# Performance work log

Measured on AMD Instinct MI355X. Metric: run time of the kernel, lower is better.

## Reference

```python
import math
import jax, jax.numpy as jnp
from jax import lax
import numpy as np

D_MODEL = 1024
BATCH = 8
SEQ = 4096
DEPTH = 4

GRID_W = 64
CTX_LEN = 256
EPS = 1e-6

MLA_HEADS = 4
MLA_Q_LORA = 256
MLA_KV_LORA = 128
MLA_NOPE = 128
MLA_ROPE = 64
MLA_V = 128
MLA_WIDTH = MLA_HEADS * MLA_V
MLA_SCALE = (MLA_NOPE + MLA_ROPE) ** -0.5
ROPE_BASE = 10000.0
Q_BLOCK = 128

CM_GROUPS = 4
CM_WIDTH = 256
CM_GROUP_DIM = CM_WIDTH // CM_GROUPS
CM_CHUNK = 128

SSD_WIDTH = 256
SSD_HEAD_DIM = 64
SSD_HEADS = SSD_WIDTH // SSD_HEAD_DIM
SSD_GROUPS = 2
SSD_STATE = 128
SSD_CONV = 3
SSD_CHUNK = 128
SSD_CONV_DIM = SSD_WIDTH + 2 * SSD_GROUPS * SSD_STATE

MIX_WIDTH = MLA_WIDTH + CM_WIDTH + SSD_WIDTH
D_FF = 4 * D_MODEL

IN_PARTS = [MLA_Q_LORA, MLA_KV_LORA, MLA_ROPE, 2 * CM_WIDTH, SSD_WIDTH, SSD_CONV_DIM, 2 * SSD_HEADS]
IN_WIDTH = sum(IN_PARTS)
IN_SPLIT_IDX = [int(i) for i in np.cumsum(IN_PARTS)[:-1]]


def rmsnorm(x, g):
    xf = x.astype(jnp.float32)
    y = xf * lax.rsqrt(jnp.mean(xf * xf, axis=-1, keepdims=True) + EPS)
    return (y * g.astype(jnp.float32)).astype(x.dtype)


def layernorm(x, g):
    xf = x.astype(jnp.float32)
    mu = jnp.mean(xf, axis=-1, keepdims=True)
    var = jnp.mean(jnp.square(xf - mu), axis=-1, keepdims=True)
    return ((xf - mu) * lax.rsqrt(var + EPS) * g.astype(jnp.float32)).astype(x.dtype)


def modulate(h, shift, scale):
    return h * (1 + scale) + shift


def split_projection(p):
    return jnp.split(p, IN_SPLIT_IDX, axis=-1)


def axial_rope_angles(n_tokens):
    rows_n = n_tokens // GRID_W
    row = jnp.repeat(jnp.arange(rows_n, dtype=jnp.float32), GRID_W)
    col = jnp.tile(jnp.arange(GRID_W, dtype=jnp.float32), rows_n)
    axis_dim = MLA_ROPE // 2
    inv_freq = ROPE_BASE ** (-jnp.arange(0, axis_dim, 2, dtype=jnp.float32) / axis_dim)
    return row[:, None] * inv_freq, col[:, None] * inv_freq


def rotate_half(x, ang):
    x1, x2 = jnp.split(x, 2, axis=-1)
    cos = jnp.cos(ang)[None, :, None, :].astype(x.dtype)
    sin = jnp.sin(ang)[None, :, None, :].astype(x.dtype)
    return jnp.concatenate([x1 * cos - x2 * sin, x1 * sin + x2 * cos], axis=-1)


def apply_axial_rope(x, ang_row, ang_col):
    xr, xc = jnp.split(x, 2, axis=-1)
    return jnp.concatenate([rotate_half(xr, ang_row), rotate_half(xc, ang_col)], axis=-1)


def mla_q(x_q, g_q, w_uq):
    b, l, _ = x_q.shape
    q = (rmsnorm(x_q, g_q) @ w_uq).reshape(b, l, MLA_HEADS, MLA_NOPE + MLA_ROPE)
    return q[..., :MLA_NOPE], q[..., MLA_NOPE:]


def mla_kv(x_kv, x_kr, g_kv, w_ukv):
    b, l, _ = x_kv.shape
    kv = (rmsnorm(x_kv, g_kv) @ w_ukv).reshape(b, l, MLA_HEADS, MLA_NOPE + MLA_V)
    return kv[..., :MLA_NOPE], x_kr[:, :, None, :], kv[..., MLA_NOPE:]


def join_heads(nope, rope):
    rope = jnp.broadcast_to(rope, nope.shape[:-1] + (MLA_ROPE,))
    return jnp.concatenate([nope, rope], axis=-1)


def softmax_attend(q, k, v):
    s = jnp.einsum('bqhd,bkhd->bhqk', q, k).astype(jnp.float32) * MLA_SCALE
    p = jax.nn.softmax(s, axis=-1).astype(v.dtype)
    return jnp.einsum('bhqk,bkhd->bqhd', p, v)


def blocked_attention(q, k, v):
    b, l, h, d = q.shape
    nb = l // Q_BLOCK
    qb = q.reshape(b, nb, Q_BLOCK, h, d).transpose(1, 0, 2, 3, 4)
    o = lax.map(lambda blk: softmax_attend(blk, k, v), qb)
    return o.transpose(1, 0, 2, 3, 4).reshape(b, l, h * v.shape[-1])


def chunk_token_mlp(x_cm, g_norm, w_s, b_s):
    b, l, _ = x_cm.shape
    u, v = jnp.split(jax.nn.gelu(x_cm), 2, axis=-1)
    v = layernorm(v, g_norm).reshape(b, l // CM_CHUNK, CM_CHUNK, CM_GROUPS, CM_GROUP_DIM)
    v = jnp.einsum('gts,bcsgd->bctgd', w_s, v) + b_s.T[:, :, None]
    return u * v.reshape(b, l, CM_WIDTH)


def depthwise_conv(x, w, bias):
    ch = x.shape[-1]
    y = lax.conv_general_dilated(x, w[:, None, :], window_strides=(1,),
                                 padding=[(SSD_CONV // 2, SSD_CONV // 2)],
                                 dimension_numbers=('NWC', 'WIO', 'NWC'),
                                 feature_group_count=ch)
    return y + bias


def segsum(a):
    t = a.shape[-1]
    x = jnp.broadcast_to(a[..., None], a.shape + (t,))
    x = jnp.where(jnp.tril(jnp.ones((t, t), dtype=bool), -1), x, 0.0)
    xs = jnp.cumsum(x, axis=-2)
    return jnp.where(jnp.tril(jnp.ones((t, t), dtype=bool), 0), xs, -jnp.inf)


def ssd_chunked_scan(x, a, bm, cm, init_state, want_y):
    b, l, h, p = x.shape
    nc = l // SSD_CHUNK
    x = x.reshape(b, nc, SSD_CHUNK, h, p)
    bm = bm.reshape(b, nc, SSD_CHUNK, h, -1)
    cm = cm.reshape(b, nc, SSD_CHUNK, h, -1)
    a = a.reshape(b, nc, SSD_CHUNK, h).transpose(0, 3, 1, 2)
    a_cum = jnp.cumsum(a, axis=-1)
    decay_to_end = jnp.exp(a_cum[..., -1:] - a_cum).transpose(0, 2, 3, 1)[..., None]
    chunk_states = jnp.einsum('bclhn,bclhp->bchpn', bm * decay_to_end, x)
    states = jnp.concatenate([init_state[:, None], chunk_states], axis=1)
    chunk_decay = jnp.exp(segsum(jnp.pad(a_cum[..., -1], ((0, 0), (0, 0), (1, 0)))))
    states = jnp.einsum('bhzc,bchpn->bzhpn', chunk_decay, states)
    final_state = states[:, -1]
    if not want_y:
        return None, final_state
    scores = jnp.einsum('bclhn,bcshn->bhcls', cm, bm) * jnp.exp(segsum(a))
    y_diag = jnp.einsum('bhcls,bcshp->bclhp', scores, x)
    decay_from_start = jnp.exp(a_cum).transpose(0, 2, 3, 1)[..., None]
    y_off = jnp.einsum('bclhn,bchpn->bclhp', cm * decay_from_start, states[:, :-1])
    return (y_diag + y_off).reshape(b, l, h, p), final_state


def flip_seq(t, rev):
    return jnp.flip(t, axis=1) if rev else t


def ssd_mixer(z, xbc, dt_raw, conv_w, conv_b, dt_bias, a_log, d_skip, g_norm, init_states, want_y):
    b, l, _ = xbc.shape
    f32 = jnp.float32
    xbc = jax.nn.silu(depthwise_conv(xbc, conv_w, conv_b)).astype(f32)
    xs, bm, cm = jnp.split(xbc, [SSD_WIDTH, SSD_WIDTH + SSD_GROUPS * SSD_STATE], axis=-1)
    xs = xs.reshape(b, l, SSD_HEADS, SSD_HEAD_DIM)
    rep = SSD_HEADS // SSD_GROUPS
    bm = jnp.repeat(bm.reshape(b, l, SSD_GROUPS, SSD_STATE), rep, axis=2)
    cm = jnp.repeat(cm.reshape(b, l, SSD_GROUPS, SSD_STATE), rep, axis=2)
    dt = jax.nn.softplus(dt_raw.astype(f32).reshape(b, l, 2, SSD_HEADS) + dt_bias.astype(f32))
    a = -jnp.exp(a_log.astype(f32))
    d = d_skip.astype(f32)
    ys, finals = [], []
    for direction in range(2):
        rev = direction == 1
        dt_d = flip_seq(dt[:, :, direction], rev)
        x_d = flip_seq(xs, rev)
        y_d, fin = ssd_chunked_scan(x_d * dt_d[..., None], dt_d * a[direction],
                                    flip_seq(bm, rev), flip_seq(cm, rev),
                                    init_states[direction].astype(f32), want_y)
        finals.append(fin)
        if want_y:
            ys.append(flip_seq(y_d, rev) + d[direction][:, None] * xs)
    final_states = jnp.stack(finals)
    if not want_y:
        return None, final_states
    y = (ys[0] + ys[1]).reshape(b, l, SSD_WIDTH).astype(z.dtype)
    return rmsnorm(y * jax.nn.silu(z), g_norm), final_states


def sq_relu_mlp(h, w1, w2):
    return jnp.square(jax.nn.relu(h @ w1)) @ w2


def setup_inputs(seed: int = 0) -> dict:
    key = jax.random.key(seed)
    ks = jax.random.split(key, 32)
    f32 = jnp.float32

    def nrm(k, shape, scale):
        return jax.random.normal(k, shape, f32) * scale

    def gain(k, shape):
        return 1.0 + 0.05 * jax.random.normal(k, shape, f32)

    dt0 = jnp.exp(jax.random.uniform(ks[20], (DEPTH, 2, SSD_HEADS), f32, math.log(1e-3), math.log(1e-1)))
    return {
        'x': nrm(ks[0], (BATCH, SEQ, D_MODEL), 1.0),
        'c': nrm(ks[1], (BATCH, D_MODEL), 1.0),
        'ctx': nrm(ks[2], (BATCH, CTX_LEN, D_MODEL), 1.0),
        'c_ctx': nrm(ks[3], (D_MODEL,), 1.0),
        'w_ada': nrm(ks[4], (DEPTH, D_MODEL, 6 * D_MODEL), 0.5 * D_MODEL ** -0.5),
        'b_ada': nrm(ks[5], (DEPTH, 6 * D_MODEL), 0.02),
        'g_pre_mix': gain(ks[6], (DEPTH, D_MODEL)),
        'g_post_mix': gain(ks[7], (DEPTH, D_MODEL)),
        'g_pre_ff': gain(ks[8], (DEPTH, D_MODEL)),
        'g_post_ff': gain(ks[9], (DEPTH, D_MODEL)),
        'w_in': nrm(ks[10], (DEPTH, D_MODEL, IN_WIDTH), D_MODEL ** -0.5),
        'g_q': gain(ks[11], (DEPTH, MLA_Q_LORA)),
        'w_uq': nrm(ks[12], (DEPTH, MLA_Q_LORA, MLA_HEADS * (MLA_NOPE + MLA_ROPE)), MLA_Q_LORA ** -0.5),
        'g_kv': gain(ks[13], (DEPTH, MLA_KV_LORA)),
        'w_ukv': nrm(ks[14], (DEPTH, MLA_KV_LORA, MLA_HEADS * (MLA_NOPE + MLA_V)), MLA_KV_LORA ** -0.5),
        'cm_norm_g': gain(ks[15], (DEPTH, CM_WIDTH)),
        'cm_w_s': nrm(ks[16], (DEPTH, CM_GROUPS, CM_CHUNK, CM_CHUNK), CM_CHUNK ** -0.5),
        'cm_b_s': 1.0 + nrm(ks[17], (DEPTH, CM_GROUPS, CM_CHUNK), 0.02),
        'ssd_conv_w': nrm(ks[18], (DEPTH, SSD_CONV, SSD_CONV_DIM), SSD_CONV ** -0.5),
        'ssd_conv_b': nrm(ks[19], (DEPTH, SSD_CONV_DIM), 0.02),
        'ssd_dt_bias': dt0 + jnp.log(-jnp.expm1(-dt0)),
        'ssd_a_log': jnp.log(jax.random.uniform(ks[21], (DEPTH, 2, SSD_HEADS), f32, 1.0, 16.0)),
        'ssd_d': gain(ks[22], (DEPTH, 2, SSD_HEADS)),
        'ssd_norm_g': gain(ks[23], (DEPTH, SSD_WIDTH)),
        'w_out': nrm(ks[24], (DEPTH, MIX_WIDTH, D_MODEL), MIX_WIDTH ** -0.5),
        'w_ff1': nrm(ks[25], (DEPTH, D_MODEL, D_FF), D_MODEL ** -0.5),
        'w_ff2': nrm(ks[26], (DEPTH, D_FF, D_MODEL), D_FF ** -0.5),
    }


def reference(x, c, ctx, c_ctx, w_ada, b_ada, g_pre_mix, g_post_mix, g_pre_ff, g_post_ff,
              w_in, g_q, w_uq, g_kv, w_ukv, cm_norm_g, cm_w_s, cm_b_s,
              ssd_conv_w, ssd_conv_b, ssd_dt_bias, ssd_a_log, ssd_d, ssd_norm_g,
              w_out, w_ff1, w_ff2):
    b, n_lat, _ = x.shape
    n_ctx = ctx.shape[1]
    ang_row, ang_col = axial_rope_angles(n_lat)
# ... rest of the reference not shown
```

## Files before the change

### kernel.hip

```cpp
#include <hip/hip_runtime.h>
#include <hip/hip_cooperative_groups.h>
#include <cstdio>
namespace cg = cooperative_groups;

#define DI __device__ __forceinline__
typedef unsigned short u16;
using bf16x8 = __attribute__((ext_vector_type(8))) short;
using s16x4 = __attribute__((ext_vector_type(4))) short;
using f32x16 = __attribute__((ext_vector_type(16))) float;
using u32x4 = __attribute__((ext_vector_type(4))) unsigned;
using u32x2 = __attribute__((ext_vector_type(2))) unsigned;
using f32x4 = __attribute__((ext_vector_type(4))) float;
typedef __bf16 bf2_t __attribute__((ext_vector_type(2)));
typedef float f2_t __attribute__((ext_vector_type(2)));
#define MFMA(a, b, c) __builtin_amdgcn_mfma_f32_32x32x16_bf16((a), (b), (c), 0, 0, 0)

constexpr int NB = 8, SEQ = 4096, CTX = 256, SP = 4352, T = NB * SP, D = 1024, DFF = 4096;
constexpr int NIN = 1992, NINP = 2048, NCH = 34, DEPTH = 4;
constexpr int NTHR = 512;
constexpr int VT = 256;
constexpr int VSMEM = 75 * 1024;
constexpr int SMEM_BYTES = 2 * VSMEM;
constexpr float EPS = 1e-6f;

// ... 15 lines not shown

DI int ltid() { int t = threadIdx.x; asm volatile("" : "+v"(t)); return t; }
DI int lbid() { int t = blockIdx.x; asm volatile("" : "+s"(t)); return t; }
DI int crow(int e, int h) { return (e & 3) + 8 * (e >> 2) + 4 * h; }
DI unsigned pack2(float a, float b) {
  f2_t v = {a, b};
  bf2_t r = __builtin_convertvector(v, bf2_t);
  return __builtin_bit_cast(unsigned, r);
}
DI u16 f2bf(float a) { return (u16)(pack2(a, 0.f) & 0xffffu); }
DI float bf2f(u16 v) { return __uint_as_float(((unsigned)v) << 16); }
DI float bflo(unsigned w) { return __uint_as_float(w << 16); }
DI float bfhi(unsigned w) { return __uint_as_float(w & 0xffff0000u); }
DI bf16x8 pack8(float a0, float a1, float a2, float a3, float a4, float a5, float a6, float a7) {
  u32x4 u;
  u.x = pack2(a0, a1); u.y = pack2(a2, a3); u.z = pack2(a4, a5); u.w = pack2(a6, a7);
  return __builtin_bit_cast(bf16x8, u);
}
DI float wave_sum(float v) {
#pragma unroll
  for (int o = 32; o > 0; o >>= 1) v += __shfl_xor(v, o);
  return v;
}
DI float silu_f(float y) { return y / (1.f + __expf(-y)); }
DI float gelu_f(float x) {
  float u = 0.7978845608028654f * (x + 0.044715f * x * x * x);
  float t = 1.f - 2.f / (1.f + __expf(2.f * u));
  return 0.5f * x * (1.f + t);
}
DI float softplus_f(float x) { return x > 20.f ? x : log1pf(__expf(x)); }
DI float uw(const u32x4& v, int i) {
  unsigned w = (i >> 1) == 0 ? v.x : (i >> 1) == 1 ? v.y : (i >> 1) == 2 ? v.z : v.w;
  return (i & 1) ? bfhi(w) : bflo(w);
}

template <bool HAS_T, class ElemF, class StoreF, class StoreTF, class UseTF>
DI void gemm_tile(const u16* __restrict__ A, int lda, const u16* __restrict__ Bt, int ldb, int K, int m0, int n0,
                  char* smem, ElemF elem, StoreF store, StoreTF storeT, UseTF useT) {
  constexpr int LS = 72;
  constexpr int STAGE = 2 * 256 * LS;
  u16* base = (u16*)smem;
  const int tid = ltid(), lane = tid & 63, wid = tid >> 6, wm = wid >> 2, wn = wid & 3, r = lane & 31, h = lane >> 5;
  f32x16 acc[4][2];
#pragma unroll
  for (int i = 0; i < 4; ++i)
#pragma unroll
    for (int j = 0; j < 2; ++j)
#pragma unroll
      for (int e = 0; e < 16; ++e) acc[i][j][e] = 0.f;
  u32x4 ra[4], rb[4];
// ... 71 lines not shown
    }
  } else {
#pragma unroll
    for (int i = 0; i < 4; ++i)
#pragma unroll
      for (int j = 0; j < 2; ++j)
#pragma unroll
        for (int q4 = 0; q4 < 4; ++q4) {
          u32x2 w;
          w.x = pack2(acc[i][j][4 * q4], acc[i][j][4 * q4 + 1]);
          w.y = pack2(acc[i][j][4 * q4 + 2], acc[i][j][4 * q4 + 3]);
          *(u32x2*)(stg + (i * 32 + r) * 72 + j * 32 + 8 * q4 + 4 * h) = w;
        }
    __builtin_amdgcn_wave_barrier();
#pragma unroll 4
    for (int t = 0; t < 16; ++t) {
      const int id = lane + 64 * t, rl = id >> 3, cp = id & 7;
      u32x4 v = *(const u32x4*)(stg + rl * 72 + cp * 8);
      store(m0 + wm * 128 + rl, n0 + wn * 64 + cp * 8, v);
    }
  }
}

DI int xcd_tile(int it, int ntiles) {
  const int b = lbid(), g = gridDim.x;
  const int local = (b >> 3) + it * (g >> 3);
  const int per = ntiles >> 3;
  return local < per ? (b & 7) * per + local : -1;
}

DI void conv_tile(const float* __restrict__ src, int K, int N, u16* __restrict__ dst, const float* __restrict__ scale,
                  int tk, int tn, char* smem) {
  float* tile = (float*)smem;
  const int tid = ltid(), tx = tid & 63, ty = tid >> 6;
  const int k0 = tk * 64, n0 = tn * 64;
  __syncthreads();
#pragma unroll 4
  for (int i = 0; i < 8; ++i) {
    int kr = ty + 8 * i;
    float v = 0.f;
    if (n0 + tx < N) v = src[(size_t)(k0 + kr) * N + n0 + tx];
    if (scale) v *= scale[k0 + kr];
    tile[kr * 65 + tx] = v;
  }
  __syncthreads();
#pragma unroll 4
  for (int i = 0; i < 8; ++i) {
    int nr = ty + 8 * i;
    dst[(size_t)(n0 + nr) * K + k0 + tx] = f2bf(tile[tx * 65 + nr]);
  }
}
// ... 48 lines not shown
      red2 = fmaf(-k, -1.7484555314695172e-07f, red2);
      p.ropetab[2 * i] = __cosf(red2);
      p.ropetab[2 * i + 1] = __sinf(red2);
    }
  }
}

DI void ew_phase(const Params& p, int layer, int kind) {
  const int tid = ltid(), lane = tid & 63, wid = __builtin_amdgcn_readfirstlane(tid >> 6);
  const bool has_branch = !(kind == 0 && layer == 0);
  const bool src_in = (layer == 0 && kind <= 1);
  const bool store_x = has_branch;
  const int blayer = (kind == 1) ? layer : (kind == 0 ? layer - 1 : DEPTH - 1);
  const float* gpost = (kind == 1) ? p.g_post_mix + blayer * D : p.g_post_ff + (blayer < 0 ? 0 : blayer) * D;
  const int gate_off = (kind == 1) ? 2 * D : 5 * D;
  const float* gpre = (kind == 0) ? p.g_pre_mix + layer * D : p.g_pre_ff + (kind == 1 ? layer : 0) * D;
  const int shift_off = (kind == 0) ? 0 : 3 * D, scale_off = (kind == 0) ? D : 4 * D;
  const float* xl = src_in ? p.x : p.out;
  const float* xc = src_in ? p.ctx : p.xctx;
  for (int rg = lbid(); rg < T / 8; rg += gridDim.x) {
    const int row = rg * 8 + wid;
    const int b = row / SP, s = row - b * SP;
    const bool lat = s < SEQ;
    if (kind == 2 && !lat) continue;
    const size_t xoff = lat ? ((size_t)(b * SEQ + s) * D) : ((size_t)(b * CTX + s - SEQ) * D);
    const unsigned long long msk = lat ? ~0ull : 0ull;
    const float* xs = (const float*)(((unsigned long long)xl & msk) | ((unsigned long long)xc & ~msk)) + xoff;
    float* xd = (float*)(((unsigned long long)p.out & msk) | ((unsigned long long)p.xctx & ~msk)) + xoff;
    const int mi = lat ? b : 8;
    f32x4 xv[4];
#pragma unroll
    for (int i = 0; i < 4; ++i) xv[i] = *(const f32x4*)(xs + lane * 4 + 256 * i);
    if (has_branch) {
      const float* modb = p.mod + (size_t)(blayer * 9 + mi) * 6144 + gate_off;
      f32x4 yv[4];
      const u16* ysrc = (kind == 1) ? p.Y : p.F;
#pragma unroll
      for (int i = 0; i < 4; ++i) {
        u32x2 w = *(const u32x2*)(ysrc + (size_t)row * D + lane * 4 + 256 * i);
        yv[i] = f32x4{bflo(w.x), bfhi(w.x), bflo(w.y), bfhi(w.y)};
      }
      float ss = 0.f;
#pragma unroll
      for (int i = 0; i < 4; ++i) ss += yv[i].x * yv[i].x + yv[i].y * yv[i].y + yv[i].z * yv[i].z + yv[i].w * yv[i].w;
      ss = wave_sum(ss);
      const float rstd = rsqrtf(ss * (1.f / D) + EPS);
#pragma unroll
// ... 117 lines not shown
    gemm_tile<true>(
        p.P + 256, NINP, p.wt_ukv, 128, 128, m0, n0, smem,
        [&](int mb, int nb, f32x16& acc, int r, int h) {
          const float sc = rs[mb - m0 + r];
#pragma unroll
          for (int e = 0; e < 16; ++e) acc[e] *= sc;
        },
        [&](int row, int col, u32x4 v) { *(u32x4*)(p.Kn + (size_t)row * 512 + tn * 128 + (col - n0)) = v; },
        [&](int col, int row, u32x4 v) { *(u32x4*)(vbase + (size_t)(col - n0 - 128) * SP + (row - m0)) = v; },
        [](int wn) { return wn >= 2; });
  }
}

DI void cm_tasks(const Params& p, int layer, char* smem) {
  const int ftid = ltid(), vb = ftid >> 8, tid = ftid & 255;
  u16* vnT = (u16*)(smem + vb * VSMEM);
  const int lane = tid & 63, wid = tid >> 6, r = lane & 31, h = lane >> 5;
  const float* gn = p.cm_norm_g + layer * 256;
  const float* bs = p.cm_b_s + layer * 512;
  for (int t0 = lbid() * 2; t0 < NB * NCH; t0 += gridDim.x * 2) {
    const int task = t0 + vb;
    const int row0 = task * 128;
    __syncthreads();
    for (int i = 0; i < 32; ++i) {
      const int s = wid * 32 + i;
      const u16* src = p.P + (size_t)(row0 + s) * NINP + 704;
      float v[4];
      float sum = 0.f;
#pragma unroll
      for (int q = 0; q < 4; ++q) {
        v[q] = gelu_f(bf2f(src[lane + 64 * q]));
        sum += v[q];
      }
      const float mean = wave_sum(sum) * (1.f / 256.f);
      float var = 0.f;
#pragma unroll
      for (int q = 0; q < 4; ++q) {
        v[q] -= mean;
        var += v[q] * v[q];
      }
      const float rstd = rsqrtf(wave_sum(var) * (1.f / 256.f) + EPS);
#pragma unroll
      for (int q = 0; q < 4; ++q) vnT[(lane + 64 * q) * 136 + s] = f2bf(v[q] * rstd * gn[lane + 64 * q]);
    }
    __syncthreads();
    const int t = wid * 32 + r;
// ... 7 lines not shown
        f32x16 acc;
#pragma unroll
        for (int e = 0; e < 16; ++e) acc[e] = 0.f;
#pragma unroll
        for (int kk = 0; kk < 8; ++kk) {
          bf16x8 a = *(const bf16x8*)(vnT + (g * 64 + cb * 32 + r) * 136 + kk * 16 + h * 8);
          acc = MFMA(a, wf[kk], acc);
        }
#pragma unroll
        for (int q4 = 0; q4 < 4; ++q4) {
          const int ch0 = g * 64 + cb * 32 + 8 * q4 + 4 * h;
          u32x2 uwd = *(const u32x2*)(p.P + (size_t)(row0 + t) * NINP + 448 + ch0);
          float u0 = gelu_f(bflo(uwd.x)), u1 = gelu_f(bfhi(uwd.x)), u2 = gelu_f(bflo(uwd.y)), u3 = gelu_f(bfhi(uwd.y));
          u32x2 w;
          w.x = pack2(u0 * (acc[4 * q4] + bias), u1 * (acc[4 * q4 + 1] + bias));
          w.y = pack2(u2 * (acc[4 * q4 + 2] + bias), u3 * (acc[4 * q4 + 3] + bias));
          *(u32x2*)(p.H + (size_t)(row0 + t) * D + 512 + ch0) = w;
        }
      }
    }
  }
}

DI void conv8(const Params& p, int layer, int row, int ch, bool hasPrev, bool hasNext, float out[8]) {
  const u16* base = p.P + (size_t)row * NINP + 1216 + ch;
  u32x4 cur = *(const u32x4*)base;
  u32x4 prv = u32x4{0u, 0u, 0u, 0u}, nxt = u32x4{0u, 0u, 0u, 0u};
  if (hasPrev) prv = *(const u32x4*)(base - NINP);
  if (hasNext) nxt = *(const u32x4*)(base + NINP);
  const float* cw = p.conv_w + (size_t)layer * 3 * 768 + ch;
  const float* cb = p.conv_b + layer * 768 + ch;
#pragma unroll
  for (int e = 0; e < 8; ++e) {
    float y = cw[e] * uw(prv, e) + cw[768 + e] * uw(cur, e) + cw[1536 + e] * uw(nxt, e) + cb[e];
    out[e] = silu_f(y);
  }
}

DI void ssd_dt_arrays(const Params& p, int layer, int row0, int hh, int t, float* arr) {
  float* dt0 = arr;
  float* dt1 = arr + 128;
  float* c0 = arr + 256;
  float* s1 = arr + 384;
  float* a0 = arr + 512;
  float* a1 = arr + 640;
  const float d0 = softplus_f(p.dtraw[(size_t)(row0 + t) * 8 + hh] + p.dt_bias[layer * 8 + hh]);
  const float d1 = softplus_f(p.dtraw[(size_t)(row0 + t) * 8 + 4 + hh] + p.dt_bias[layer * 8 + 4 + hh]);
  dt0[t] = d0;
  dt1[t] = d1;
  a0[t] = -d0 * __expf(p.a_log[layer * 8 + hh]);
  a1[t] = -d1 * __expf(p.a_log[layer * 8 + 4 + hh]);
}
DI void ssd_cum_arrays(int t, float* arr) {
  float* c0 = arr + 256;
  float* s1 = arr + 384;
  const float* a0 = arr + 512;
  const float* a1 = arr + 640;
  float s = 0.f;
  for (int k = 0; k <= t; ++k) s += a0[k];
  c0[t] = s;
  s = 0.f;
  for (int k = 127; k >= t; --k) s += a1[k];
  s1[t] = s;
}

DI void ssd_s1_tasks(const Params& p, int layer, char* smem) {
  const int ftid = ltid(), vb = ftid >> 8, tid = ftid & 255;
  u16* xsT0 = (u16*)(smem + vb * VSMEM);
  u16* xsT1 = xsT0 + 64 * 136;
  u16* BT = xsT1 + 64 * 136;
  float* arr = (float*)(BT + 128 * 136);
  float* w0 = arr + 768;
  float* w1 = w0 + 128;
  const int lane = tid & 63, wid = tid >> 6, r = lane & 31, h = lane >> 5;
  for (int t0 = lbid() * 2; t0 < NB * NCH * 4; t0 += gridDim.x * 2) {
    const int task = t0 + vb;
    const int hh = task & 3, bc = task >> 2, c = bc % NCH, b = bc / NCH;
    const int g = hh >> 1;
    const int row0 = bc * 128;
    const bool cPrev = (c != 0 && c != 32), cNext = (c != 31 && c != 33);
    __syncthreads();
    if (tid < 128) ssd_dt_arrays(p, layer, row0, hh, tid, arr);
    __syncthreads();
    if (tid < 128) ssd_cum_arrays(tid, arr);
    __syncthreads();
    if (tid < 128) {
      const float* dt0 = arr;
      const float* dt1 = arr + 128;
      const float* c0 = arr + 256;
      const float* s1 = arr + 384;
      w0[tid] = __expf(c0[127] - c0[tid]) * dt0[tid];
      w1[tid] = __expf(s1[0] - s1[tid]) * dt1[tid];
      if (tid == 0) {
        p.atot[((size_t)bc * 2 + 0) * 4 + hh] = c0[127];
        p.atot[((size_t)bc * 2 + 1) * 4 + hh] = s1[0];
      }
    }
    __syncthreads();
#pragma unroll 1
    for (int i = 0; i < 4; ++i) {
      const int id = tid + VT * i, t = id >> 3, cp = id & 7;
      float v[8];
      conv8(p, layer, row0 + t, hh * 64 + cp * 8, cPrev || t > 0, cNext || t < 127, v);
      const float f0 = w0[t], f1 = w1[t];
#pragma unroll
      for (int e = 0; e < 8; ++e) {
        xsT0[(cp * 8 + e) * 136 + t] = f2bf(v[e] * f0);
        xsT1[(cp * 8 + e) * 136 + t] = f2bf(v[e] * f1);
      }
    }
#pragma unroll 1
    for (int i = 0; i < 8; ++i) {
      const int id = tid + VT * i, t = id >> 4, cp = id & 15;
      float v[8];
      conv8(p, layer, row0 + t, 256 + g * 128 + cp * 8, cPrev || t > 0, cNext || t < 127, v);
#pragma unroll
      for (int e = 0; e < 8; ++e) BT[(cp * 8 + e) * 136 + t] = f2bf(v[e]);
    }
    __syncthreads();
#pragma unroll
    for (int d = 0; d < 2; ++d) {
      const u16* xsT = d ? xsT1 : xsT0;
#pragma unroll
      for (int pb = 0; pb < 2; ++pb) {
        f32x16 acc;
#pragma unroll
        for (int e = 0; e < 16; ++e) acc[e] = 0.f;
#pragma unroll
        for (int kk = 0; kk < 8; ++kk) {
          bf16x8 a = *(const bf16x8*)(xsT + (pb * 32 + r) * 136 + kk * 16 + h * 8);
          bf16x8 bb = *(const bf16x8*)(BT + (wid * 32 + r) * 136 + kk * 16 + h * 8);
          acc = MFMA(a, bb, acc);
        }
        float* dst = p.CS + ((((size_t)bc * 2 + d) * 4 + hh) * 64 + pb * 32) * 128 + wid * 32 + r;
#pragma unroll
        for (int e = 0; e < 16; ++e) dst[(size_t)crow(e, h) * 128] = acc[e];
      }
    }
// ... 12 lines not shown
      else c = i < 2 ? 33 - i : 33 - i;
      const size_t bc = (size_t)b * NCH + c;
      float* ptr = p.CS + ((bc * 2 + d) * 4 + hh) * 8192 + e;
      const float v = *ptr;
      const float dec = __expf(p.atot[(bc * 2 + d) * 4 + hh]);
      *ptr = st;
      st = dec * st + v;
    }
  }
}

template <int G>
DI float ssd_s3_group(const Params& p, int layer, int bc, bool cPrev, bool cNext, u16* Bg, u16* xsT, float* arr, int tid) {
  f32x16 y[4];
#pragma unroll
  for (int i = 0; i < 4; ++i)
#pragma unroll
    for (int e = 0; e < 16; ++e) y[i][e] = 0.f;
  const int lane = tid & 63, wid = tid >> 6, r = lane & 31, h = lane >> 5;
  const int l = wid * 32 + r;
  const int row0 = bc * 128;
  __syncthreads();
  ssd_dt_arrays(p, layer, row0, 2 * G + (tid >> 7), tid & 127, arr + (tid >> 7) * 768);
#pragma unroll 1
  for (int i = 0; i < 8; ++i) {
    const int id = tid + VT * i, t = id >> 4, cp = id & 15;
    float v[8];
    conv8(p, layer, row0 + t, 512 + G * 128 + cp * 8, cPrev || t > 0, cNext || t < 127, v);
    *(bf16x8*)(Bg + t * 136 + cp * 8) = pack8(v[0], v[1], v[2], v[3], v[4], v[5], v[6], v[7]);
  }
#pragma unroll 1
  for (int i = 0; i < 8; ++i) {
    const int id = tid + VT * i, t = id >> 4, cp = id & 15;
    float v[8];
    conv8(p, layer, row0 + t, G * 128 + cp * 8, cPrev || t > 0, cNext || t < 127, v);
#pragma unroll
    for (int e = 0; e < 8; ++e) xsT[(cp * 8 + e) * 136 + t] = f2bf(v[e]);
  }
  __syncthreads();
  ssd_cum_arrays(tid & 127, arr + (tid >> 7) * 768);
  bf16x8 cf[8];
#pragma unroll
  for (int kk = 0; kk < 8; ++kk) cf[kk] = *(const bf16x8*)(Bg + l * 136 + kk * 16 + h * 8);
  __syncthreads();
#pragma unroll 1
  for (int i = 0; i < 8; ++i) {
    const int id = tid + VT * i, t = id >> 4, cp = id & 15;
    float v[8];
    conv8(p, layer, row0 + t, 256 + G * 128 + cp * 8, cPrev || t > 0, cNext || t < 127, v);
    *(bf16x8*)(Bg + t * 136 + cp * 8) = pack8(v[0], v[1], v[2], v[3], v[4], v[5], v[6], v[7]);
  }
  __syncthreads();
  float ss = 0.f;
#pragma unroll 1
  for (int hd2 = 0; hd2 < 2; ++hd2) {
    const int hh = 2 * G + hd2;
    const float* ah = arr + hd2 * 768;
    const float c0l = ah[256 + l], s1l = ah[384 + l];
    f32x16 y[2];
#pragma unroll
    for (int i = 0; i < 2; ++i)
#pragma unroll
      for (int e = 0; e < 16; ++e) y[i][e] = 0.f;
#pragma unroll 1
    for (int sb = 0; sb < 4; ++sb) {
      f32x16 gt;
#pragma unroll
      for (int e = 0; e < 16; ++e) gt[e] = 0.f;
#pragma unroll
      for (int kk = 0; kk < 8; ++kk) {
        bf16x8 a = *(const bf16x8*)(Bg + (sb * 32 + r) * 136 + kk * 16 + h * 8);
        gt = MFMA(a, cf[kk], gt);
// ... 69 lines not shown
  const int l = wid * 32 + r;
  for (int t0 = lbid() * 2; t0 < NB * NCH; t0 += gridDim.x * 2) {
    const int bc = t0 + vb, c = bc % NCH;
    const int row0 = bc * 128;
    const bool cPrev = (c != 0 && c != 32), cNext = (c != 31 && c != 33);
    float ss = ssd_s3_group<0>(p, layer, bc, cPrev, cNext, Bg, xsT, arr, tid);
    ss += ssd_s3_group<1>(p, layer, bc, cPrev, cNext, Bg, xsT, arr, tid);
    ss += __shfl_xor(ss, 32);
    const float rstd = rsqrtf(ss * (1.f / 256.f) + EPS);
    const float* gn = p.ssd_norm_g + layer * 256;
#pragma unroll 4
    for (int i = 0; i < 32; ++i) {
      const int ch0 = (i >> 2) * 32 + 8 * (i & 3) + 4 * h;
      f32x4 v = *(const f32x4*)(p.ytmp + (size_t)(row0 + l) * 256 + ch0);
      f32x4 gv = *(const f32x4*)(gn + ch0);
      u32x2 w;
      w.x = pack2(v.x * rstd * gv.x, v.y * rstd * gv.y);
      w.y = pack2(v.z * rstd * gv.z, v.w * rstd * gv.w);
      *(u32x2*)(p.H + (size_t)(row0 + l) * D + 768 + ch0) = w;
    }
  }
}

DI void attn_tasks(const Params& p, char* smem) {
  u16* Ks = (u16*)smem;
  u16* Vs = Ks + 64 * 200;
  const int tid = ltid(), lane = tid & 63, wid = tid >> 6, r = lane & 31, h = lane >> 5;
  const float sc = 0.07216878364870322f * 1.4426950408889634f;
  for (int task = lbid(); task < NB * 4 * 17; task += gridDim.x) {
    int b, hd, qt;
    if (task < 512) {
      qt = task & 15; hd = (task >> 4) & 3; b = task >> 6;
    } else {
      const int t2 = task - 512;
      qt = 16; hd = t2 & 3; b = t2 >> 2;
    }
    const int koff = (qt < 16) ? 0 : SEQ;
    const int nkt = ((qt < 16) ? SP : CTX) / 64;
    const int qrow = b * SP + qt * 256 + wid * 32 + r;
    bf16x8 qf[12];
#pragma unroll
    for (int kk = 0; kk < 12; ++kk) qf[kk] = *(const bf16x8*)(p.Q + (size_t)qrow * 768 + hd * 192 + kk * 16 + h * 8);
    f32x16 o[4];
#pragma unroll
    for (int i = 0; i < 4; ++i)
#pragma unroll
      for (int e = 0; e < 16; ++e) o[i][e] = 0.f;
    float m_run = -1e30f, l_run = 0.f;
    u32x4 kn[2], kr[1], vv[2];
    const u16* knb = p.Kn + ((size_t)(b * SP + koff) + (tid >> 4)) * 512 + hd * 128 + (tid & 15) * 8;
    const u16* krb = p.Kr + ((size_t)(b * SP + koff) + (tid >> 3)) * 64 + (tid & 7) * 8;
    const u16* vb = p.Vt + ((size_t)(b * 4 + hd) * 128 + (tid >> 3)) * SP + koff + (tid & 7) * 8;
#pragma unroll
    for (int i = 0; i < 2; ++i) kn[i] = *(const u32x4*)(knb + (size_t)(32 * i) * 512);
    kr[0] = *(const u32x4*)(krb);
#pragma unroll
    for (int i = 0; i < 2; ++i) vv[i] = *(const u32x4*)(vb + (size_t)(64 * i) * SP);
    for (int kt = 0; kt < nkt; ++kt) {
      __syncthreads();
#pragma unroll
      for (int i = 0; i < 2; ++i) *(u32x4*)(Ks + ((tid >> 4) + 32 * i) * 200 + (tid & 15) * 8) = kn[i];
      *(u32x4*)(Ks + (tid >> 3) * 200 + 128 + (tid & 7) * 8) = kr[0];
#pragma unroll
      for (int i = 0; i < 2; ++i) {
        u16* dst = Vs + ((tid >> 3) + 64 * i) * 68 + (tid & 7) * 8;
        *(u32x2*)dst = u32x2{vv[i].x, vv[i].y};
        *(u32x2*)(dst + 4) = u32x2{vv[i].z, vv[i].w};
      }
      __syncthreads();
      if (kt + 1 < nkt) {
        const size_t ko = (size_t)(kt + 1) * 64;
#pragma unroll
        for (int i = 0; i < 2; ++i) kn[i] = *(const u32x4*)(knb + (ko + 32 * i) * 512);
        kr[0] = *(const u32x4*)(krb + ko * 64);
#pragma unroll
        for (int i = 0; i < 2; ++i) vv[i] = *(const u32x4*)(vb + (size_t)(64 * i) * SP + ko);
      }
      f32x16 st[2];
#pragma unroll
      for (int kb = 0; kb < 2; ++kb) {
#pragma unroll
        for (int e = 0; e < 16; ++e) st[kb][e] = 0.f;
#pragma unroll
        for (int kk = 0; kk < 12; ++kk) {
          bf16x8 a = *(const bf16x8*)(Ks + (kb * 32 + r) * 200 + kk * 16 + h * 8);
          st[kb] = MFMA(a, qf[kk], st[kb]);
        }
      }
      float mx = st[0][0];
#pragma unroll
      for (int kb = 0; kb < 2; ++kb)
#pragma unroll
        for (int e = 0; e < 16; ++e) mx = fmaxf(mx, st[kb][e]);
      mx = fmaxf(mx, __shfl_xor(mx, 32));
      const float m_new = fmaxf(m_run, mx * sc);
      const float alpha = __builtin_amdgcn_exp2f(m_run - m_new);
      m_run = m_new;
      float ls = 0.f;
#pragma unroll
      for (int kb = 0; kb < 2; ++kb)
#pragma unroll
        for (int e = 0; e < 16; ++e) {
          float pv = __builtin_amdgcn_exp2f(fmaf(st[kb][e], sc, -m_new));
          ls += pv;
          st[kb][e] = pv;
        }
      l_run = l_run * alpha + ls;
#pragma unroll
      for (int i = 0; i < 4; ++i)
#pragma unroll
        for (int e = 0; e < 16; ++e) o[i][e] *= alpha;
#pragma unroll
      for (int ks = 0; ks < 4; ++ks) {
        const int kb = ks >> 1, s2 = ks & 1;
        bf16x8 pf = pack8(st[kb][8 * s2], st[kb][8 * s2 + 1], st[kb][8 * s2 + 2], st[kb][8 * s2 + 3], st[kb][8 * s2 + 4],
                          st[kb][8 * s2 + 5], st[kb][8 * s2 + 6], st[kb][8 * s2 + 7]);
#pragma unroll
        for (int db = 0; db < 4; ++db) {
          const u16* vr = Vs + (db * 32 + r) * 68 + ks * 16 + 4 * h;
          s16x4 lo = *(const s16x4*)vr, hi = *(const s16x4*)(vr + 8);
          bf16x8 a = __builtin_shufflevector(lo, hi, 0, 1, 2, 3, 4, 5, 6, 7);
          o[db] = MFMA(a, pf, o[db]);
        }
      }
    }
    const float ltot = l_run + __shfl_xor(l_run, 32);
    const float inv = 1.f / ltot;
    u16* orow = p.H + (size_t)qrow * D + hd * 128;
#pragma unroll
    for (int db = 0; db < 4; ++db)
#pragma unroll
      for (int q4 = 0; q4 < 4; ++q4) {
        u32x2 w;
        w.x = pack2(o[db][4 * q4] * inv, o[db][4 * q4 + 1] * inv);
        w.y = pack2(o[db][4 * q4 + 2] * inv, o[db][4 * q4 + 3] * inv);
        *(u32x2*)(orow + db * 32 + 8 * q4 + 4 * h) = w;
      }
  }
}

constexpr int NPHASE = 1 + DEPTH * 9 + 1;

DI void run_phase(const Params& p, int ph, char* smem) {
  if (ph == 0) { prologue_phase(p, smem); return; }
  if (ph == NPHASE - 1) { ew_phase(p, DEPTH, 2); return; }
  const int layer = (ph - 1) / 9, sub = (ph - 1) % 9;
  const int MT = T / 256;
  auto noT = [](int, int, u32x4) {};
  auto neverT = [](int) { return false; };
  switch (sub) {
    case 0: {
      ew_phase(p, layer, 0);
      convert_weights(p.w_in + (size_t)layer * D * NIN, D, NIN, NINP, p.wt_in, nullptr, smem);
      convert_weights(p.w_uq + (size_t)layer * 256 * 768, 256, 768, 768, p.wt_uq, p.g_q + layer * 256, smem);
      convert_weights(p.w_ukv + (size_t)layer * 128 * 1024, 128, 1024, 1024, p.wt_ukv, p.g_kv + layer * 128, smem);
      convert_weights(p.w_out + (size_t)layer * D * D, D, D, D, p.wt_out, nullptr, smem);
      for (int i = lbid() * NTHR + ltid(); i < 4 * 128 * 128; i += gridDim.x * NTHR)
        p.wsb[i] = f2bf(p.cm_w_s[(size_t)layer * 65536 + i]);
    } break;
    case 1: {
      for (int it = 0;; ++it) {
        const int t = xcd_tile(it, MT * 8);
        if (t < 0) break;
        const int tm = t >> 3, tn = t & 7;
        gemm_tile<false>(
            p.H, D, p.wt_in, D, D, tm * 256, tn * 256, smem,
            [&](int mb, int nb, f32x16& acc, int r, int h) {
              if (nb == 1984) {
                f32x4 v = {acc[0], acc[1], acc[2], acc[3]};
                *(f32x4*)(p.dtraw + (size_t)(mb + r) * 8 + 4 * h) = v;
              }
            },
            [&](int row, int col, u32x4 v) { *(u32x4*)(p.P + (size_t)row * NINP + col) = v; }, noT, neverT);
      }
    } break;
    case 2: {
      qkv_tasks(p, smem);
      cm_tasks(p, layer, smem);
      ssd_s1_tasks(p, layer, smem);
    } break;
    case 3: ssd_scan_phase(p); break;
    case 4: {
      attn_tasks(p, smem);
      ssd_s3_tasks(p, layer, smem);
    } break;
    case 5: {
      for (int it = 0;; ++it) {
        const int t = xcd_tile(it, MT * 4);
        if (t < 0) break;
        const int tm = t >> 2, tn = t & 3;
        gemm_tile<false>(
            p.H, D, p.wt_out, D, D, tm * 256, tn * 256, smem, [](int, int, f32x16&, int, int) {},
            [&](int row, int col, u32x4 v) { *(u32x4*)(p.Y + (size_t)row * D + col) = v; }, noT, neverT);
      }
    } break;
    case 6: {
      ew_phase(p, layer, 1);
      convert_weights(p.w_ff1 + (size_t)layer * D * DFF, D, DFF, DFF, p.wt_ff1, nullptr, smem);
      convert_weights(p.w_ff2 + (size_t)layer * DFF * D, DFF, D, D, p.wt_ff2, nullptr, smem);
    } break;
    case 7: {
      for (int it = 0;; ++it) {
        const int t = xcd_tile(it, MT * 16);
        if (t < 0) break;
        const int tm = t >> 4, tn = t & 15;
        gemm_tile<false>(
            p.H, D, p.wt_ff1, D, D, tm * 256, tn * 256, smem,
            [](int, int, f32x16& acc, int, int) {
#pragma unroll
              for (int e = 0; e < 16; ++e) {
                float v = fmaxf(acc[e], 0.f);
                acc[e] = v * v;
              }
            },
            [&](int row, int col, u32x4 v) { *(u32x4*)(p.Hd + (size_t)row * DFF + col) = v; }, noT, neverT);
      }
    } break;
    case 8: {
      for (int it = 0;; ++it) {
        const int t = xcd_tile(it, MT * 4);
        if (t < 0) break;
        const int tm = t >> 2, tn = t & 3;
        gemm_tile<false>(
            p.Hd, DFF, p.wt_ff2, DFF, DFF, tm * 256, tn * 256, smem, [](int, int, f32x16&, int, int) {},
            [&](int row, int col, u32x4 v) { *(u32x4*)(p.F + (size_t)row * D + col) = v; }, noT, neverT);
      }
    } break;
  }
}

__global__ void __launch_bounds__(NTHR, 2) mega_kernel(Params p, int ph_begin, int ph_end) {
  extern __shared__ __attribute__((aligned(16))) char smem[];
  cg::grid_group grid = cg::this_grid();
  for (int ph = ph_begin; ph < ph_end; ++ph) {
    run_phase(p, ph, smem);
#ifdef PROBE_MASK
    if (ph > 0 && ph < NPHASE - 1 && ((PROBE_MASK >> ((ph - 1) % 9)) & 1)) {
      grid.sync();
      run_phase(p, ph, smem);
    }
#endif
    if (ph + 1 < ph_end) grid.sync();
  }
// ... 63 lines not shown
```

Before: 9.607 ms.

## Skip last-layer context work, pipeline attention PV, hoist conv weights, parallel cumsum

In the last layer, the output-projection and FFN GEMMs skip the trailing tiles that hold only context rows, and the post-mix elementwise pass skips context rows, since the context stream is no longer needed. Attention now keeps most of Q in shared memory to free registers and double-buffers V. Half the waves run the PV product one step behind the QK and softmax work so that MFMA and exp work can overlap. Depthwise-conv weights are loaded once per loop instead of per element, the serial SSD cumulative sums become wave prefix scans, and divisions in SiLU and GELU use the fast reciprocal. These touch many independent places and raise shared-memory use and correctness risk, for example the tile-skip assumption about where context rows sit.

```diff
diff --git a/kernel.hip b/kernel.hip
--- a/kernel.hip
+++ b/kernel.hip
@@ -61,10 +61,10 @@
   for (int o = 32; o > 0; o >>= 1) v += __shfl_xor(v, o);
   return v;
 }
-DI float silu_f(float y) { return y / (1.f + __expf(-y)); }
+DI float silu_f(float y) { return y * __builtin_amdgcn_rcpf(1.f + __expf(-y)); }
 DI float gelu_f(float x) {
   float u = 0.7978845608028654f * (x + 0.044715f * x * x * x);
-  float t = 1.f - 2.f / (1.f + __expf(2.f * u));
+  float t = 1.f - 2.f * __builtin_amdgcn_rcpf(1.f + __expf(2.f * u));
   return 0.5f * x * (1.f + t);
 }
 DI float softplus_f(float x) { return x > 20.f ? x : log1pf(__expf(x)); }
@@ -182,11 +182,11 @@
   }
 }
 
-DI int xcd_tile(int it, int ntiles) {
+DI int xcd_tile(int it, int ntiles, int skip_tail = 0) {
   const int b = lbid(), g = gridDim.x;
   const int local = (b >> 3) + it * (g >> 3);
   const int per = ntiles >> 3;
-  return local < per ? (b & 7) * per + local : -1;
+  return local < per - skip_tail ? (b & 7) * per + local : -1;
 }
 
 DI void conv_tile(const float* __restrict__ src, int K, int N, u16* __restrict__ dst, const float* __restrict__ scale,
@@ -281,7 +281,7 @@
     const int row = rg * 8 + wid;
     const int b = row / SP, s = row - b * SP;
     const bool lat = s < SEQ;
-    if (kind == 2 && !lat) continue;
+    if ((kind == 2 || (kind == 1 && layer == DEPTH - 1)) && !lat) continue;
     const size_t xoff = lat ? ((size_t)(b * SEQ + s) * D) : ((size_t)(b * CTX + s - SEQ) * D);
     const unsigned long long msk = lat ? ~0ull : 0ull;
     const float* xs = (const float*)(((unsigned long long)xl & msk) | ((unsigned long long)xc & ~msk)) + xoff;
@@ -445,6 +445,7 @@
     const int task = t0 + vb;
     const int row0 = task * 128;
     __syncthreads();
+#pragma unroll 4
     for (int i = 0; i < 32; ++i) {
       const int s = wid * 32 + i;
       const u16* src = p.P + (size_t)(row0 + s) * NINP + 704;
@@ -498,17 +499,28 @@
   }
 }
 
-DI void conv8(const Params& p, int layer, int row, int ch, bool hasPrev, bool hasNext, float out[8]) {
+struct ConvW { f32x4 w0a, w0b, w1a, w1b, w2a, w2b, ba, bb; };
+DI ConvW load_convw(const Params& p, int layer, int ch) {
+  const float* cw = p.conv_w + (size_t)layer * 3 * 768 + ch;
+  const float* cb = p.conv_b + layer * 768 + ch;
+  ConvW c;
+  c.w0a = *(const f32x4*)(cw); c.w0b = *(const f32x4*)(cw + 4);
+  c.w1a = *(const f32x4*)(cw + 768); c.w1b = *(const f32x4*)(cw + 772);
+  c.w2a = *(const f32x4*)(cw + 1536); c.w2b = *(const f32x4*)(cw + 1540);
+  c.ba = *(const f32x4*)(cb); c.bb = *(const f32x4*)(cb + 4);
+  return c;
+}
+DI float convw_get(const f32x4& a, const f32x4& b, int e) { return e < 4 ? a[e & 3] : b[e & 3]; }
+DI void conv8(const Params& p, const ConvW& c, int row, int ch, bool hasPrev, bool hasNext, float out[8]) {
   const u16* base = p.P + (size_t)row * NINP + 1216 + ch;
   u32x4 cur = *(const u32x4*)base;
-  u32x4 prv = u32x4{0u, 0u, 0u, 0u}, nxt = u32x4{0u, 0u, 0u, 0u};
-  if (hasPrev) prv = *(const u32x4*)(base - NINP);
-  if (hasNext) nxt = *(const u32x4*)(base + NINP);
-  const float* cw = p.conv_w + (size_t)layer * 3 * 768 + ch;
-  const float* cb = p.conv_b + layer * 768 + ch;
+  u32x4 prv = *(const u32x4*)(base - (hasPrev ? NINP : 0));
+  u32x4 nxt = *(const u32x4*)(base + (hasNext ? NINP : 0));
+  const float mp = hasPrev ? 1.f : 0.f, mn = hasNext ? 1.f : 0.f;
 #pragma unroll
   for (int e = 0; e < 8; ++e) {
-    float y = cw[e] * uw(prv, e) + cw[768 + e] * uw(cur, e) + cw[1536 + e] * uw(nxt, e) + cb[e];
+    float y = convw_get(c.w0a, c.w0b, e) * (mp * uw(prv, e)) + convw_get(c.w1a, c.w1b, e) * uw(cur, e) +
+              convw_get(c.w2a, c.w2b, e) * (mn * uw(nxt, e)) + convw_get(c.ba, c.bb, e);
     out[e] = silu_f(y);
   }
 }
@@ -527,17 +539,29 @@
   a0[t] = -d0 * __expf(p.a_log[layer * 8 + hh]);
   a1[t] = -d1 * __expf(p.a_log[layer * 8 + 4 + hh]);
 }
+DI float wave_incl_prefix(float x, int lane) {
+#pragma unroll
+  for (int o = 1; o < 64; o <<= 1) {
+    float y = __shfl_up(x, o);
+    if (lane >= o) x += y;
+  }
+  return x;
+}
 DI void ssd_cum_arrays(int t, float* arr) {
   float* c0 = arr + 256;
   float* s1 = arr + 384;
   const float* a0 = arr + 512;
   const float* a1 = arr + 640;
-  float s = 0.f;
-  for (int k = 0; k <= t; ++k) s += a0[k];
-  c0[t] = s;
-  s = 0.f;
-  for (int k = 127; k >= t; --k) s += a1[k];
-  s1[t] = s;
+  const int lane = t & 63, w = t >> 6;
+  const float x0 = a0[t], o0 = a0[t ^ 64], x1 = a1[t], o1 = a1[t ^ 64];
+  const float tot_o0 = wave_sum(o0), tot_o1 = wave_sum(o1), tot_x1 = wave_sum(x1);
+  float p0 = wave_incl_prefix(x0, lane);
+  float p1 = wave_incl_prefix(x1, lane);
+  if (w == 1) p0 += tot_o0;
+  float sf = tot_x1 - p1 + x1;
+  if (w == 0) sf += tot_o1;
+  c0[t] = p0;
+  s1[t] = sf;
 }
 
 DI void ssd_s1_tasks(const Params& p, int layer, char* smem) {
@@ -573,11 +597,12 @@
       }
     }
     __syncthreads();
-#pragma unroll 1
+    const ConvW cwx = load_convw(p, layer, hh * 64 + (tid & 7) * 8);
+#pragma unroll 4
     for (int i = 0; i < 4; ++i) {
       const int id = tid + VT * i, t = id >> 3, cp = id & 7;
       float v[8];
-      conv8(p, layer, row0 + t, hh * 64 + cp * 8, cPrev || t > 0, cNext || t < 127, v);
+      conv8(p, cwx, row0 + t, hh * 64 + cp * 8, cPrev || t > 0, cNext || t < 127, v);
       const float f0 = w0[t], f1 = w1[t];
 #pragma unroll
       for (int e = 0; e < 8; ++e) {
@@ -585,11 +610,12 @@
         xsT1[(cp * 8 + e) * 136 + t] = f2bf(v[e] * f1);
       }
     }
-#pragma unroll 1
+    const ConvW cwb = load_convw(p, layer, 256 + g * 128 + (tid & 15) * 8);
+#pragma unroll 4
     for (int i = 0; i < 8; ++i) {
       const int id = tid + VT * i, t = id >> 4, cp = id & 15;
       float v[8];
-      conv8(p, layer, row0 + t, 256 + g * 128 + cp * 8, cPrev || t > 0, cNext || t < 127, v);
+      conv8(p, cwb, row0 + t, 256 + g * 128 + cp * 8, cPrev || t > 0, cNext || t < 127, v);
 #pragma unroll
       for (int e = 0; e < 8; ++e) BT[(cp * 8 + e) * 136 + t] = f2bf(v[e]);
     }
@@ -648,18 +674,20 @@
   const int row0 = bc * 128;
   __syncthreads();
   ssd_dt_arrays(p, layer, row0, 2 * G + (tid >> 7), tid & 127, arr + (tid >> 7) * 768);
-#pragma unroll 1
+  const ConvW cwc = load_convw(p, layer, 512 + G * 128 + (tid & 15) * 8);
+#pragma unroll 2
   for (int i = 0; i < 8; ++i) {
     const int id = tid + VT * i, t = id >> 4, cp = id & 15;
     float v[8];
-    conv8(p, layer, row0 + t, 512 + G * 128 + cp * 8, cPrev || t > 0, cNext || t < 127, v);
+    conv8(p, cwc, row0 + t, 512 + G * 128 + cp * 8, cPrev || t > 0, cNext || t < 127, v);
     *(bf16x8*)(Bg + t * 136 + cp * 8) = pack8(v[0], v[1], v[2], v[3], v[4], v[5], v[6], v[7]);
   }
-#pragma unroll 1
+  const ConvW cwx = load_convw(p, layer, G * 128 + (tid & 15) * 8);
+#pragma unroll 2
   for (int i = 0; i < 8; ++i) {
     const int id = tid + VT * i, t = id >> 4, cp = id & 15;
     float v[8];
-    conv8(p, layer, row0 + t, G * 128 + cp * 8, cPrev || t > 0, cNext || t < 127, v);
+    conv8(p, cwx, row0 + t, G * 128 + cp * 8, cPrev || t > 0, cNext || t < 127, v);
 #pragma unroll
     for (int e = 0; e < 8; ++e) xsT[(cp * 8 + e) * 136 + t] = f2bf(v[e]);
   }
@@ -669,11 +697,12 @@
 #pragma unroll
   for (int kk = 0; kk < 8; ++kk) cf[kk] = *(const bf16x8*)(Bg + l * 136 + kk * 16 + h * 8);
   __syncthreads();
-#pragma unroll 1
+  const ConvW cwb = load_convw(p, layer, 256 + G * 128 + (tid & 15) * 8);
+#pragma unroll 2
   for (int i = 0; i < 8; ++i) {
     const int id = tid + VT * i, t = id >> 4, cp = id & 15;
     float v[8];
-    conv8(p, layer, row0 + t, 256 + G * 128 + cp * 8, cPrev || t > 0, cNext || t < 127, v);
+    conv8(p, cwb, row0 + t, 256 + G * 128 + cp * 8, cPrev || t > 0, cNext || t < 127, v);
     *(bf16x8*)(Bg + t * 136 + cp * 8) = pack8(v[0], v[1], v[2], v[3], v[4], v[5], v[6], v[7]);
   }
   __syncthreads();
@@ -789,10 +818,73 @@
   }
 }
 
+DI void attn_qk(const u16* Ks, const bf16x8 (&qf)[1], const u16* qs, f32x16 (&st)[2], int r, int h) {
+#pragma unroll
+  for (int kb = 0; kb < 2; ++kb)
+#pragma unroll
+    for (int e = 0; e < 16; ++e) st[kb][e] = 0.f;
+  const u16* kp = Ks + r * 200 + h * 8;
+#pragma unroll
+  for (int kk = 0; kk < 12; ++kk) {
+    bf16x8 k0 = *(const bf16x8*)(kp + kk * 16);
+    bf16x8 k1 = *(const bf16x8*)(kp + 32 * 200 + kk * 16);
+    bf16x8 q;
+    if (kk < 1) q = qf[kk];
+    else q = *(const bf16x8*)(qs + (kk - 1) * 512);
+    st[0] = MFMA(k0, q, st[0]);
+    st[1] = MFMA(k1, q, st[1]);
+  }
+}
+DI void attn_softmax(f32x16 (&st)[2], f32x16 (&o)[4], bf16x8 (&pf)[4], float& m_run, float& l_run, float sc) {
+  float mx = st[0][0];
+#pragma unroll
+  for (int kb = 0; kb < 2; ++kb)
+#pragma unroll
+    for (int e = 0; e < 16; ++e) mx = fmaxf(mx, st[kb][e]);
+  mx = fmaxf(mx, __shfl_xor(mx, 32));
+  const float m_new = fmaxf(m_run, mx * sc);
+  const float alpha = __builtin_amdgcn_exp2f(m_run - m_new);
+  m_run = m_new;
+  float ls = 0.f;
+#pragma unroll
+  for (int kb = 0; kb < 2; ++kb)
+#pragma unroll
+    for (int e = 0; e < 16; ++e) {
+      float pv = __builtin_amdgcn_exp2f(fmaf(st[kb][e], sc, -m_new));
+      ls += pv;
+      st[kb][e] = pv;
+    }
+  l_run = l_run * alpha + ls;
+#pragma unroll
+  for (int i = 0; i < 4; ++i)
+#pragma unroll
+    for (int e = 0; e < 16; ++e) o[i][e] *= alpha;
+#pragma unroll
+  for (int ks = 0; ks < 4; ++ks) {
+    const int kb = ks >> 1, s2 = ks & 1;
+    pf[ks] = pack8(st[kb][8 * s2], st[kb][8 * s2 + 1], st[kb][8 * s2 + 2], st[kb][8 * s2 + 3], st[kb][8 * s2 + 4],
+                   st[kb][8 * s2 + 5], st[kb][8 * s2 + 6], st[kb][8 * s2 + 7]);
+  }
+}
+DI void attn_pv(const u16* Vs, const bf16x8 (&pf)[4], f32x16 (&o)[4], int r, int h) {
+#pragma unroll
+  for (int ks = 0; ks < 4; ++ks) {
+#pragma unroll
+    for (int db = 0; db < 4; ++db) {
+      const u16* vr = Vs + (db * 32 + r) * 68 + ks * 16 + 4 * h;
+      s16x4 lo = *(const s16x4*)vr, hi = *(const s16x4*)(vr + 8);
+      bf16x8 a = __builtin_shufflevector(lo, hi, 0, 1, 2, 3, 4, 5, 6, 7);
+      o[db] = MFMA(a, pf[ks], o[db]);
+    }
+  }
+}
+
 DI void attn_tasks(const Params& p, char* smem) {
   u16* Ks = (u16*)smem;
-  u16* Vs = Ks + 64 * 200;
-  const int tid = ltid(), lane = tid & 63, wid = tid >> 6, r = lane & 31, h = lane >> 5;
+  u16* Vs0 = Ks + 64 * 200;
+  const int tid = ltid(), lane = tid & 63, wid = __builtin_amdgcn_readfirstlane(tid >> 6), r = lane & 31, h = lane >> 5;
+  const bool late = wid >= 4;
+  u16* qs = Vs0 + 2 * 128 * 68 + wid * (11 * 512) + lane * 8;
   const float sc = 0.07216878364870322f * 1.4426950408889634f;
   for (int task = lbid(); task < NB * 4 * 17; task += gridDim.x) {
     int b, hd, qt;
@@ -805,14 +897,22 @@
     const int koff = (qt < 16) ? 0 : SEQ;
     const int nkt = ((qt < 16) ? SP : CTX) / 64;
     const int qrow = b * SP + qt * 256 + wid * 32 + r;
-    bf16x8 qf[12];
-#pragma unroll
-    for (int kk = 0; kk < 12; ++kk) qf[kk] = *(const bf16x8*)(p.Q + (size_t)qrow * 768 + hd * 192 + kk * 16 + h * 8);
+    bf16x8 qf[1];
+#pragma unroll
+    for (int kk = 0; kk < 1; ++kk) qf[kk] = *(const bf16x8*)(p.Q + (size_t)qrow * 768 + hd * 192 + kk * 16 + h * 8);
+#pragma unroll
+    for (int kk = 1; kk < 12; ++kk)
+      *(bf16x8*)(qs + (kk - 1) * 512) = *(const bf16x8*)(p.Q + (size_t)qrow * 768 + hd * 192 + kk * 16 + h * 8);
     f32x16 o[4];
 #pragma unroll
     for (int i = 0; i < 4; ++i)
 #pragma unroll
       for (int e = 0; e < 16; ++e) o[i][e] = 0.f;
+    bf16x8 pf[4];
+#pragma unroll
+    for (int i = 0; i < 4; ++i)
+#pragma unroll
+      for (int e = 0; e < 8; ++e) pf[i][e] = 0;
     float m_run = -1e30f, l_run = 0.f;
     u32x4 kn[2], kr[1], vv[2];
     const u16* knb = p.Kn + ((size_t)(b * SP + koff) + (tid >> 4)) * 512 + hd * 128 + (tid & 15) * 8;
@@ -824,6 +924,7 @@
 #pragma unroll
     for (int i = 0; i < 2; ++i) vv[i] = *(const u32x4*)(vb + (size_t)(64 * i) * SP);
     for (int kt = 0; kt < nkt; ++kt) {
+      u16* Vs = Vs0 + (kt & 1) * (128 * 68);
       __syncthreads();
 #pragma unroll
       for (int i = 0; i < 2; ++i) *(u32x4*)(Ks + ((tid >> 4) + 32 * i) * 200 + (tid & 15) * 8) = kn[i];
@@ -835,62 +936,24 @@
         *(u32x2*)(dst + 4) = u32x2{vv[i].z, vv[i].w};
       }
       __syncthreads();
-      if (kt + 1 < nkt) {
-        const size_t ko = (size_t)(kt + 1) * 64;
+      {
+        const size_t ko = (size_t)(kt + 1 < nkt ? kt + 1 : kt) * 64;
 #pragma unroll
         for (int i = 0; i < 2; ++i) kn[i] = *(const u32x4*)(knb + (ko + 32 * i) * 512);
         kr[0] = *(const u32x4*)(krb + ko * 64);
 #pragma unroll
         for (int i = 0; i < 2; ++i) vv[i] = *(const u32x4*)(vb + (size_t)(64 * i) * SP + ko);
       }
-      f32x16 st[2];
-#pragma unroll
-      for (int kb = 0; kb < 2; ++kb) {
-#pragma unroll
-        for (int e = 0; e < 16; ++e) st[kb][e] = 0.f;
-#pragma unroll
-        for (int kk = 0; kk < 12; ++kk) {
-          bf16x8 a = *(const bf16x8*)(Ks + (kb * 32 + r) * 200 + kk * 16 + h * 8);
-          st[kb] = MFMA(a, qf[kk], st[kb]);
-        }
-      }
-      float mx = st[0][0];
-#pragma unroll
-      for (int kb = 0; kb < 2; ++kb)
-#pragma unroll
-        for (int e = 0; e < 16; ++e) mx = fmaxf(mx, st[kb][e]);
-      mx = fmaxf(mx, __shfl_xor(mx, 32));
-      const float m_new = fmaxf(m_run, mx * sc);
-      const float alpha = __builtin_amdgcn_exp2f(m_run - m_new);
-      m_run = m_new;
-      float ls = 0.f;
-#pragma unroll
-      for (int kb = 0; kb < 2; ++kb)
-#pragma unroll
-        for (int e = 0; e < 16; ++e) {
-          float pv = __builtin_amdgcn_exp2f(fmaf(st[kb][e], sc, -m_new));
-          ls += pv;
-          st[kb][e] = pv;
-        }
-      l_run = l_run * alpha + ls;
-#pragma unroll
-      for (int i = 0; i < 4; ++i)
-#pragma unroll
-        for (int e = 0; e < 16; ++e) o[i][e] *= alpha;
-#pragma unroll
-      for (int ks = 0; ks < 4; ++ks) {
-        const int kb = ks >> 1, s2 = ks & 1;
-        bf16x8 pf = pack8(st[kb][8 * s2], st[kb][8 * s2 + 1], st[kb][8 * s2 + 2], st[kb][8 * s2 + 3], st[kb][8 * s2 + 4],
-                          st[kb][8 * s2 + 5], st[kb][8 * s2 + 6], st[kb][8 * s2 + 7]);
-#pragma unroll
-        for (int db = 0; db < 4; ++db) {
-          const u16* vr = Vs + (db * 32 + r) * 68 + ks * 16 + 4 * h;
-          s16x4 lo = *(const s16x4*)vr, hi = *(const s16x4*)(vr + 8);
-          bf16x8 a = __builtin_shufflevector(lo, hi, 0, 1, 2, 3, 4, 5, 6, 7);
-          o[db] = MFMA(a, pf, o[db]);
-        }
-      }
-    }
+      __builtin_amdgcn_sched_barrier(0);
+      if (late && kt > 0) attn_pv(Vs0 + ((kt - 1) & 1) * (128 * 68), pf, o, r, h);
+      {
+        f32x16 st[2];
+        attn_qk(Ks, qf, qs, st, r, h);
+        attn_softmax(st, o, pf, m_run, l_run, sc);
+      }
+      if (!late) attn_pv(Vs, pf, o, r, h);
+    }
+    if (late) attn_pv(Vs0 + ((nkt - 1) & 1) * (128 * 68), pf, o, r, h);
     const float ltot = l_run + __shfl_xor(l_run, 32);
     const float inv = 1.f / ltot;
     u16* orow = p.H + (size_t)qrow * D + hd * 128;
@@ -912,6 +975,7 @@
   if (ph == 0) { prologue_phase(p, smem); return; }
   if (ph == NPHASE - 1) { ew_phase(p, DEPTH, 2); return; }
   const int layer = (ph - 1) / 9, sub = (ph - 1) % 9;
+  const bool last = layer == DEPTH - 1;
   const int MT = T / 256;
   auto noT = [](int, int, u32x4) {};
   auto neverT = [](int) { return false; };
@@ -949,11 +1013,19 @@
     case 3: ssd_scan_phase(p); break;
     case 4: {
       attn_tasks(p, smem);
+#ifdef PROBE_ATTN
+      __syncthreads();
+      attn_tasks(p, smem);
+#endif
       ssd_s3_tasks(p, layer, smem);
+#ifdef PROBE_S3
+      __syncthreads();
+      ssd_s3_tasks(p, layer, smem);
+#endif
     } break;
     case 5: {
       for (int it = 0;; ++it) {
-        const int t = xcd_tile(it, MT * 4);
+        const int t = xcd_tile(it, MT * 4, last ? 4 : 0);
         if (t < 0) break;
         const int tm = t >> 2, tn = t & 3;
         gemm_tile<false>(
@@ -968,7 +1040,7 @@
     } break;
     case 7: {
       for (int it = 0;; ++it) {
-        const int t = xcd_tile(it, MT * 16);
+        const int t = xcd_tile(it, MT * 16, last ? 16 : 0);
         if (t < 0) break;
         const int tm = t >> 4, tn = t & 15;
         gemm_tile<false>(
@@ -985,7 +1057,7 @@
     } break;
     case 8: {
       for (int it = 0;; ++it) {
-        const int t = xcd_tile(it, MT * 4);
+        const int t = xcd_tile(it, MT * 4, last ? 4 : 0);
         if (t < 0) break;
         const int tm = t >> 2, tn = t & 3;
         gemm_tile<false>(
```

Result: faster. 9.320 ms (-3.0%).
